# Optimization experiments

Hardware: AMD Instinct MI355X
Metric: run time of the kernel (lower is better)

The kernel has to match this reference:

```python
import math
import jax
import jax.numpy as jnp
from jax import lax
import numpy as np


D_MODEL = 1024
BATCH = 8
SEQ = 4096
DEPTH = 2

CHUNK = 64
N_BRANCH = 4
BRANCH_W = 512
SGU_BLOCK = 128
SGU_GROUPS = 4
SGU_GW = BRANCH_W // SGU_GROUPS
LRU_W = BRANCH_W
LRU_HEADS = 8
LRU_HD = LRU_W // LRU_HEADS
LRU_CONV = 4
LRU_C = 8.0
GDN_HEADS = 4
GDN_DK = 128
GDN_DV = 128
GDN_CONV = 4
POOL_WINDOWS = (2, 4, 8, 16)
POOL_GROUPS = 4
POOL_GW = BRANCH_W // POOL_GROUPS
D_FF = 2816
EPS = 1e-6
IN_SIZES = (BRANCH_W, BRANCH_W, LRU_W, LRU_W, GDN_HEADS * GDN_DK, GDN_HEADS * GDN_DK,
            GDN_HEADS * GDN_DV, GDN_HEADS * GDN_DV, GDN_HEADS, GDN_HEADS, BRANCH_W,
            N_BRANCH * D_MODEL)
P_IN = sum(IN_SIZES)


F32 = jnp.float32


def rms_norm(x, g):
    xf = x.astype(F32)
    y = xf * lax.rsqrt(jnp.mean(xf * xf, axis=-1, keepdims=True) + EPS)
    return (y * g.astype(F32)).astype(x.dtype)


def swiglu(h, wg, wu, wd):
    a = jnp.einsum('bsd,df->bsf', h, wg)
    b = jnp.einsum('bsd,df->bsf', h, wu)
    return jnp.einsum('bsf,fd->bsd', jax.nn.silu(a) * b, wd)


def causal_dwconv(x, w):
    K = w.shape[0]
    S = x.shape[1]
    xp = jnp.pad(x, ((0, 0), (K - 1, 0), (0, 0)))
    y = xp[:, 0:S] * w[0]
    for k in range(1, K):
        y = y + xp[:, k:k + S] * w[k]
    return y


def l2norm(t):
    return t * lax.rsqrt(jnp.sum(t * t, axis=-1, keepdims=True) + EPS)


def sgu_mixer(u, v, ln_g, ln_b, w_s, b_s):
    B, S, _ = u.shape
    u = jax.nn.gelu(u)
    vf = jax.nn.gelu(v).astype(F32)
    mu = jnp.mean(vf, axis=-1, keepdims=True)
    var = jnp.mean(jnp.square(vf - mu), axis=-1, keepdims=True)
    vn = (vf - mu) * lax.rsqrt(var + EPS) * ln_g.astype(F32) + ln_b.astype(F32)
    n = S // SGU_BLOCK
    vb = vn.reshape(B, n, SGU_BLOCK, SGU_GROUPS, SGU_GW)
    pos_chunk = jnp.arange(SGU_BLOCK) // CHUNK
    mask = pos_chunk[:, None] >= pos_chunk[None, :]
    w = jnp.where(mask[None], w_s.astype(F32), 0.0)
    mixed = jnp.einsum('gij,bnjgc->bnigc', w, vb) + b_s.astype(F32).T[None, None, :, :, None]
    return u * mixed.reshape(B, S, BRANCH_W).astype(u.dtype)


def rglru_mixer(xb, gate, conv_w, conv_b, wa, ba, wx, bx, lam):
    B, S, _ = xb.shape
    xc = (causal_dwconv(xb, conv_w) + conv_b).astype(F32)
    xh = xc.reshape(B, S, LRU_HEADS, LRU_HD)
    r = jax.nn.sigmoid(jnp.einsum('bshi,hij->bshj', xh, wa.astype(F32)).reshape(B, S, LRU_W) + ba.astype(F32))
    i = jax.nn.sigmoid(jnp.einsum('bshi,hij->bshj', xh, wx.astype(F32)).reshape(B, S, LRU_W) + bx.astype(F32))
    log_a = -LRU_C * r * jax.nn.softplus(-lam.astype(F32))
    a = jnp.exp(log_a)
    mult = jnp.sqrt(-jnp.expm1(2.0 * log_a))
    b = mult * (i * xc)

    def combine(left, right):
        a1, b1 = left
        a2, b2 = right
        return a1 * a2, a2 * b1 + b2

    _, h = lax.associative_scan(combine, (a, b), axis=1)
    return (h * jax.nn.gelu(gate.astype(F32))).astype(xb.dtype)


def gated_deltanet_mixer(q, k, v, z, beta_pre, alpha_pre, conv_w, a_log, dt_bias, norm_g):
    B, S, _ = q.shape
    H, C = GDN_HEADS, CHUNK
    n = S // C
    qkv = jax.nn.silu(causal_dwconv(jnp.concatenate([q, k, v], axis=-1), conv_w)).astype(F32)
    q, k, v = jnp.split(qkv, [H * GDN_DK, 2 * H * GDN_DK], axis=-1)
    q = l2norm(q.reshape(B, S, H, GDN_DK)) * (GDN_DK ** -0.5)
    k = l2norm(k.reshape(B, S, H, GDN_DK))
    v = v.reshape(B, S, H, GDN_DV)
    beta = jax.nn.sigmoid(beta_pre.astype(F32))
    g = -jnp.exp(a_log.astype(F32)) * jax.nn.softplus(alpha_pre.astype(F32) + dt_bias.astype(F32))

    def chunks(t):
        t = t.reshape((B, n, C, H) + t.shape[3:])
        return jnp.moveaxis(t, 3, 1)

    qc, kc, vc = chunks(q), chunks(k), chunks(v)
    bc, gc = chunks(beta), chunks(g)
    gcum = jnp.cumsum(gc, axis=-1)
    idx = jnp.arange(C)
    incl = idx[:, None] >= idx[None, :]
    strict = idx[:, None] > idx[None, :]
    decay = jnp.exp(jnp.where(incl, gcum[..., :, None] - gcum[..., None, :], -jnp.inf))
    kb = kc * bc[..., None]
    a_mat = jnp.where(strict, jnp.einsum('bhnid,bhnjd->bhnij', kb, kc) * decay, 0.0)
    eye = jnp.eye(C, dtype=F32)
    t_mat = lax.linalg.triangular_solve(eye + a_mat, jnp.broadcast_to(eye, a_mat.shape),
                                        left_side=True, lower=True, unit_diagonal=True)
    u = jnp.einsum('bhnij,bhnjd->bhnid', t_mat, vc * bc[..., None])
    w = jnp.einsum('bhnij,bhnjd->bhnid', t_mat, kb * jnp.exp(gcum)[..., None])
    attn = jnp.where(incl, jnp.einsum('bhnid,bhnjd->bhnij', qc, kc) * decay, 0.0)

    def step(state, inp):
        q_i, k_i, u_i, w_i, g_i, attn_i = inp
        v_new = u_i - jnp.einsum('bhcd,bhde->bhce', w_i, state)
        o = (jnp.einsum('bhcd,bhde->bhce', q_i * jnp.exp(g_i)[..., None], state)
             + jnp.einsum('bhij,bhje->bhie', attn_i, v_new))
        g_last = g_i[..., -1]
        state = (state * jnp.exp(g_last)[..., None, None]
                 + jnp.einsum('bhcd,bhce->bhde', k_i * jnp.exp(g_last[..., None] - g_i)[..., None], v_new))
        return state, o

    xs = tuple(jnp.moveaxis(t, 2, 0) for t in (qc, kc, u, w, gcum, attn))
    state0 = jnp.zeros((B, H, GDN_DK, GDN_DV), F32)
    _, o = lax.scan(step, state0, xs)
    o = jnp.transpose(o, (1, 0, 3, 2, 4)).reshape(B, S, H, GDN_DV)
    o = o * lax.rsqrt(jnp.mean(o * o, axis=-1, keepdims=True) + EPS) * norm_g.astype(F32)
    o = o * jax.nn.silu(z.astype(F32).reshape(B, S, H, GDN_DV))
    return o.reshape(B, S, H * GDN_DV).astype(z.dtype)


def pool_mixer(xd, w_pool, scale):
    B, S, _ = xd.shape
    xf = xd.astype(F32).reshape(B, S, POOL_GROUPS, POOL_GW)
    cs = jnp.cumsum(xf, axis=1)
    t = jnp.arange(S)
    outs = []
    for gi, win in enumerate(POOL_WINDOWS):
        c = cs[:, :, gi]
        prev = jnp.pad(c, ((0, 0), (win, 0), (0, 0)))[:, :S]
        cnt = jnp.minimum(t + 1, win).astype(F32)[None, :, None]
        outs.append((c - prev) / cnt - xf[:, :, gi])
    pooled = jnp.stack(outs, axis=2)
    y = jnp.einsum('bsgc,gcd->bsgd', pooled, w_pool.astype(F32)).reshape(B, S, BRANCH_W)
    return (y * scale.astype(F32)).astype(xd.dtype)


def setup_inputs(seed: int = 0) -> dict:
    key = jax.random.key(seed)
    ks = iter(jax.random.split(key, 40))
    L, D = DEPTH, D_MODEL

    def nrm(shape, scale):
        return jax.random.normal(next(ks), shape, F32) * scale

    def gain(shape):
        return 1.0 + 0.02 * jax.random.normal(next(ks), shape, F32)

    x = jax.random.normal(next(ks), (BATCH, SEQ, D), F32)
    ff1_norm = gain((L, D))
    ff1_wg = nrm((L, D, D_FF), D ** -0.5)
    ff1_wu = nrm((L, D, D_FF), D ** -0.5)
    ff1_wd = nrm((L, D_FF, D), D_FF ** -0.5)
    mix_norm = gain((L, D))
    w_in = nrm((L, D, P_IN), D ** -0.5)
    sgu_ln_g = gain((L, BRANCH_W))
    sgu_ln_b = nrm((L, BRANCH_W), 0.02)
    sgu_w = nrm((L, SGU_GROUPS, SGU_BLOCK, SGU_BLOCK), 0.5 * SGU_BLOCK ** -0.5)
    sgu_b = 1.0 + nrm((L, SGU_GROUPS, SGU_BLOCK), 0.1)
    lru_conv_w = nrm((L, LRU_CONV, LRU_W), LRU_CONV ** -0.5)
    lru_conv_b = nrm((L, LRU_W), 0.02)
    lru_wa = nrm((L, LRU_HEADS, LRU_HD, LRU_HD), LRU_HD ** -0.5)
    lru_ba = nrm((L, LRU_W), 0.02)
    lru_wx = nrm((L, LRU_HEADS, LRU_HD, LRU_HD), LRU_HD ** -0.5)
    lru_bx = nrm((L, LRU_W), 0.02)
    a_c = jax.random.uniform(next(ks), (L, LRU_W), F32, minval=0.9, maxval=0.999)
    a_base = a_c ** (1.0 / LRU_C)
    lru_lambda = jnp.log(a_base) - jnp.log1p(-a_base)
    gdn_conv_w = nrm((L, GDN_CONV, GDN_HEADS * (2 * GDN_DK + GDN_DV)), GDN_CONV ** -0.5)
    gdn_a_log = jnp.log(jax.random.uniform(next(ks), (L, GDN_HEADS), F32, minval=1.0, maxval=16.0))
    lo, hi = math.log(1e-3), math.log(1e-1)
    dt = jnp.exp(jax.random.uniform(next(ks), (L, GDN_HEADS), F32) * (hi - lo) + lo)
    gdn_dt_bias = dt + jnp.log(-jnp.expm1(-dt))
    gdn_norm_g = gain((L, GDN_DV))
    pool_w = nrm((L, POOL_GROUPS, POOL_GW, POOL_GW), POOL_GW ** -0.5)
    pool_scale = 1.0 + nrm((L, BRANCH_W), 0.1)
    w_branch = nrm((L, N_BRANCH, BRANCH_W, D), BRANCH_W ** -0.5)
    w_out = nrm((L, D, D), D ** -0.5)
    ff2_norm = gain((L, D))
    ff2_wg = nrm((L, D, D_FF), D ** -0.5)
    ff2_wu = nrm((L, D, D_FF), D ** -0.5)
    ff2_wd = nrm((L, D_FF, D), D_FF ** -0.5)
    final_norm = gain((D,))
    return {'x': x, 'ff1_norm': ff1_norm, 'ff1_wg': ff1_wg, 'ff1_wu': ff1_wu, 'ff1_wd': ff1_wd,
            'mix_norm': mix_norm, 'w_in': w_in, 'sgu_ln_g': sgu_ln_g, 'sgu_ln_b': sgu_ln_b,
            'sgu_w': sgu_w, 'sgu_b': sgu_b, 'lru_conv_w': lru_conv_w, 'lru_conv_b': lru_conv_b,
            'lru_wa': lru_wa, 'lru_ba': lru_ba, 'lru_wx': lru_wx, 'lru_bx': lru_bx,
            'lru_lambda': lru_lambda, 'gdn_conv_w': gdn_conv_w, 'gdn_a_log': gdn_a_log,
            'gdn_dt_bias': gdn_dt_bias, 'gdn_norm_g': gdn_norm_g, 'pool_w': pool_w,
            'pool_scale': pool_scale, 'w_branch': w_branch, 'w_out': w_out,
            'ff2_norm': ff2_norm, 'ff2_wg': ff2_wg, 'ff2_wu': ff2_wu, 'ff2_wd': ff2_wd,
            'final_norm': final_norm}


def reference(x, ff1_norm, ff1_wg, ff1_wu, ff1_wd, mix_norm, w_in, sgu_ln_g, sgu_ln_b,
              sgu_w, sgu_b, lru_conv_w, lru_conv_b, lru_wa, lru_ba, lru_wx, lru_bx,
              lru_lambda, gdn_conv_w, gdn_a_log, gdn_dt_bias, gdn_norm_g, pool_w,
              pool_scale, w_branch, w_out, ff2_norm, ff2_wg, ff2_wu, ff2_wd, final_norm):
    B, S, _ = x.shape
    split_at = np.cumsum(IN_SIZES)[:-1].tolist()
    for l in range(DEPTH):
        x = x + 0.5 * swiglu(rms_norm(x, ff1_norm[l]), ff1_wg[l], ff1_wu[l], ff1_wd[l])
        h = rms_norm(x, mix_norm[l])
        proj = jnp.einsum('bsd,dp->bsp', h, w_in[l])
        (a_u, a_v, b_x, b_g, c_q, c_k, c_v, c_z, c_beta, c_alpha, d_x,
         gate_pre) = jnp.split(proj, split_at, axis=-1)
        y_a = sgu_mixer(a_u, a_v, sgu_ln_g[l], sgu_ln_b[l], sgu_w[l], sgu_b[l])
        y_b = rglru_mixer(b_x, b_g, lru_conv_w[l], lru_conv_b[l], lru_wa[l], lru_ba[l],
                          lru_wx[l], lru_bx[l], lru_lambda[l])
        y_c = gated_deltanet_mixer(c_q, c_k, c_v, c_z, c_beta, c_alpha, gdn_conv_w[l],
                                   gdn_a_log[l], gdn_dt_bias[l], gdn_norm_g[l])
        y_d = pool_mixer(d_x, pool_w[l], pool_scale[l])
        ys = jnp.stack([y_a, y_b, y_c, y_d], axis=2)
        br = jnp.einsum('bsgc,gcd->bsgd', ys, w_branch[l])
        gates = jax.nn.sigmoid(gate_pre.astype(F32)).astype(x.dtype).reshape(B, S, N_BRANCH, D_MODEL)
        merged = jnp.sum(gates * br, axis=2)
# ... rest of the reference not shown
```

## Files before the change

### kernel.hip

```cpp
#include <hip/hip_runtime.h>
#include <hip/hip_cooperative_groups.h>
#include <cstdio>
namespace cg = cooperative_groups;

#ifndef MULTI_LAUNCH
#define MULTI_LAUNCH 0
#endif

#ifndef PH_MASK
#define PH_MASK 0xFFFFF
#endif
#define PHON(k) if constexpr ((PH_MASK >> (k)) & 1)
#define LAS __attribute__((address_space(3)))
typedef unsigned short bf16_t;
typedef short bf16x8 __attribute__((ext_vector_type(8)));
typedef short bf16x4 __attribute__((ext_vector_type(4)));
typedef float f32x4 __attribute__((ext_vector_type(4)));
typedef unsigned u32x4 __attribute__((ext_vector_type(4)));
typedef unsigned u32x2 __attribute__((ext_vector_type(2)));

constexpr int T = 32768, D = 1024, DFF = 2816, NSLAB = 2, TS = T / NSLAB, SEQ = 4096, PW = 8960, PIN = 8712;
constexpr int PC_AU = 0, PC_AV = 512, PC_BX = 1024, PC_BG = 1536, PC_CQ = 2048, PC_CK = 2560, PC_CV = 3072, PC_CZ = 3584, PC_DX = 4096, PC_GATE = 4608, PC_AB = 8704;
constexpr float EPS = 1e-6f;
constexpr int NTHR = 512;
// ... 6 lines not shown
constexpr size_t WS_WOUT = WS_WB + (size_t)4 * 1024 * 512 * 2;
constexpr size_t WS_WGU2 = WS_WOUT + (size_t)1024 * 1024 * 2;
constexpr size_t WS_WD2 = WS_WGU2 + (size_t)5632 * 1024 * 2;
constexpr size_t WS_WAXT = WS_WD2 + (size_t)1024 * 2816 * 2;
constexpr size_t WS_PWT = WS_WAXT + 131072;
constexpr size_t WS_PROJ = WS_PWT + 131072;
constexpr size_t WS_H = WS_PROJ + (size_t)TS * PW * 2;
constexpr size_t WS_YS = WS_H + (size_t)T * D * 2;
constexpr size_t WS_AB = WS_YS + (size_t)4 * TS * 512 * 2;
constexpr size_t WS_HALO = WS_AB + (size_t)TS * 8 * 4;
constexpr size_t WS_AEND = WS_HALO + (size_t)(TS / 64) * 3 * 1536 * 2;
constexpr size_t WS_HEND = WS_AEND + (size_t)(TS / 64) * 512 * 4;
constexpr size_t WS_CARRY = WS_HEND + (size_t)(TS / 64) * 512 * 4;
constexpr size_t WS_EDEC = WS_CARRY + (size_t)(TS / 64) * 512 * 4;
constexpr size_t WS_BAR = WS_EDEC + 4096;
constexpr size_t WS_END = WS_BAR + 16384;

struct Params { const float* in[31]; float* out; unsigned char* ws; int ph_lo, ph_hi; };

__device__ __forceinline__ int ltid() { int t = threadIdx.x; asm volatile("" : "+v"(t)); return t; }
__device__ __forceinline__ int lbid() { int t = blockIdx.x; asm volatile("" : "+s"(t)); return t; }
__device__ __forceinline__ int lgdim() { int t = gridDim.x; asm volatile("" : "+s"(t)); return t; }
__device__ __forceinline__ int zz() { int z; asm volatile("s_mov_b32 %0, 0" : "=s"(z)); return z; }
template <class P> __device__ __forceinline__ P* lptr(P* q) { asm volatile("" : "+s"(q)); return q; }
__device__ __forceinline__ float bf2f(unsigned short b) { return __uint_as_float(((unsigned)b) << 16); }
__device__ __forceinline__ unsigned cvt_pk_bf16(float lo, float hi) { unsigned r; asm("v_cvt_pk_bf16_f32 %0, %1, %2" : "=v"(r) : "v"(lo), "v"(hi)); return r; }
__device__ __forceinline__ unsigned short f2bf(float f) { return (unsigned short)(cvt_pk_bf16(f, 0.f) & 0xffffu); }
__device__ __forceinline__ float lo_bf(unsigned w) { return __uint_as_float(w << 16); }
__device__ __forceinline__ float hi_bf(unsigned w) { return __uint_as_float(w & 0xffff0000u); }
__device__ __forceinline__ float sigmoidf_(float x) { return 1.0f / (1.0f + __expf(-x)); }
__device__ __forceinline__ float siluf_(float x) { return x / (1.0f + __expf(-x)); }
// ... 177 lines not shown
        const bool last = (u.g == 3);
#pragma unroll
        for (int ai = 0; ai < 2; ++ai)
#pragma unroll
            for (int m = 0; m < 4; ++m) {
                const int row = row0 + ai * HALF + m * 16;
                const bf16_t* gp = P + (size_t)row * PW + PC_GATE + u.g * D + col0;
#pragma unroll
                for (int bj = 0; bj < 2; ++bj) {
                    const u32x4 g0 = *(const u32x4*)(gp + bj * HALF);
                    float f[8];
                    if (!last) {
                        const u32x4 g1 = *(const u32x4*)(gp + D + bj * HALF);
#pragma unroll
                        for (int q = 0; q < 4; ++q) {
                            f[2 * q] = (1.0f + __expf(-lo_bf(g1[q]))) / (1.0f + __expf(-lo_bf(g0[q])));
                            f[2 * q + 1] = (1.0f + __expf(-hi_bf(g1[q]))) / (1.0f + __expf(-hi_bf(g0[q])));
                        }
                    } else {
#pragma unroll
                        for (int q = 0; q < 4; ++q) { f[2 * q] = 1.0f / (1.0f + __expf(-lo_bf(g0[q]))); f[2 * q + 1] = 1.0f / (1.0f + __expf(-hi_bf(g0[q]))); }
                    }
#pragma unroll
                    for (int n = 0; n < 2; ++n)
#pragma unroll
                        for (int j = 0; j < 4; ++j) acc[ai][bj][m][n][j] *= f[n * 4 + j];
                    if (last) {
                        const f32x4 v0 = acc[ai][bj][m][0], v1 = acc[ai][bj][m][1];
                        u32x4 w; w.x = cvt_pk_bf16(v0[0], v0[1]); w.y = cvt_pk_bf16(v0[2], v0[3]); w.z = cvt_pk_bf16(v1[0], v1[1]); w.w = cvt_pk_bf16(v1[2], v1[3]);
                        *(u32x4*)(O + (size_t)row * D + col0 + bj * HALF) = w;
                    }
                    __builtin_amdgcn_sched_barrier(0);
                }
            }
    }
};
// ... 251 lines not shown
        const int k = tt + 16;
        const int cnt = min(pos0 + tt + 1, WIN);
        Al[tt * 520 + c] = f2bf(s / (float)cnt - xv[k]);
        if (tt < 63) s += xv[k + 1] - xv[k + 1 - WIN];
    }
}
__device__ __forceinline__ void pool_tile(LAS unsigned char* lds, const Params& p, int l, const bf16_t* proj, bf16_t* yd, bf16_t* halo, const bf16_t* pwt, int tile) {
    const int tid = ltid(), wid = tid >> 6, lane = tid & 63, fr = lane & 15, fq = lane >> 4;
    const int t0 = tile * 64, pos0 = t0 % SEQ;
    LAS bf16_t* Al = (LAS bf16_t*)lds;
    {
        const int c = tid, g = wid >> 1;
        const bf16_t* xcol = proj + (size_t)t0 * PW + PC_DX + c;
        if (g == 0) pool_rows<2>(Al, xcol, c, pos0); else if (g == 1) pool_rows<4>(Al, xcol, c, pos0); else if (g == 2) pool_rows<8>(Al, xcol, c, pos0); else pool_rows<16>(Al, xcol, c, pos0);
    }
    if ((tile + 1) % 64 != 0) {
        for (int e = tid; e < 4608; e += NTHR) { const int r = e / 1536, cc = e % 1536; halo[((size_t)(tile + 1) * 3 + r) * 1536 + cc] = proj[(size_t)(t0 + 61 + r) * PW + PC_CQ + cc]; }
    }
    __syncthreads();
    {
        const int g = wid >> 1, nh = wid & 1;
        f32x4 acc[4][4];
#pragma unroll
        for (int m = 0; m < 4; ++m)
#pragma unroll
            for (int n = 0; n < 4; ++n) acc[m][n] = (f32x4){0.f, 0.f, 0.f, 0.f};
#pragma unroll
        for (int ks = 0; ks < 4; ++ks) {
            bf16x8 bfr[4];
#pragma unroll
            for (int n = 0; n < 4; ++n) bfr[n] = *(const bf16x8*)(pwt + ((size_t)(g * 128 + (nh * 4 + n) * 16 + fr)) * 128 + ks * 32 + fq * 8);
#pragma unroll
            for (int m = 0; m < 4; ++m) { const bf16x8 af = *(const LAS bf16x8*)(Al + (m * 16 + fr) * 520 + g * 128 + ks * 32 + fq * 8);
// ... 54 lines not shown
            h = a * h + sqrtf(om) * ig * xc[tt]; Ap *= a;
            if (mode) { const float gt = bf2f(*gcol); gcol += PW; *ycol = f2bf(h * geluf_(gt)); ycol += 512; }
        }
        __syncthreads();
    }
    if (!mode) { Aend[(size_t)tile * 512 + c] = Ap; Hend[(size_t)tile * 512 + c] = h; }
}
__device__ __forceinline__ void lru_carry(const float* Aend, const float* Hend, float* carry) {
    const int gid = lbid() * NTHR + ltid();
    if (gid < (TS / SEQ) * 512) {
        const int bl = gid >> 9, c = gid & 511; float h = 0.f;
        for (int n = 0; n < 64; ++n) { const size_t o = (size_t)(bl * 64 + n) * 512 + c; carry[o] = h; h = Aend[o] * h + Hend[o]; }
    }
}

__device__ __forceinline__ void gdn_prep(LAS unsigned char* lds, const Params& p, int l, bf16_t* proj, const float* AB, const bf16_t* halo, float* edec, int item) {
    const int tid = ltid(), wid = tid >> 6, lane = tid & 63, fr = lane & 15, fq = lane >> 4;
    const int bl = item >> 8, n = (item & 255) >> 2, hh = item & 3, ch = bl * 64 + n, t0 = ch * 64;
    LAS bf16_t* Kl = (LAS bf16_t*)lds;
    LAS bf16_t* Ql = (LAS bf16_t*)(lds + 17408);
    LAS float* RHS = (LAS float*)(lds + 34816);
    LAS float* Am = (LAS float*)(lds + 100352);
    LAS float* gc = (LAS float*)(lds + 116736);
    LAS float* bt = (LAS float*)(lds + 116992);
    const int t = tid >> 3, d0 = (tid & 7) * 16;
    float qkv[3][16];
#pragma unroll
    for (int sec = 0; sec < 3; ++sec) {
        const int colh = sec * 512 + hh * 128 + d0;
        float a[16];
#pragma unroll
        for (int e = 0; e < 16; ++e) a[e] = 0.f;
#pragma unroll
        for (int k = 0; k < 4; ++k) {
            const int tt = t - 3 + k;
            const bf16_t* src = nullptr;
            if (tt >= 0) src = proj + (size_t)(t0 + tt) * PW + PC_CQ + colh; else if (n > 0) src = halo + ((size_t)ch * 3 + (tt + 3)) * 1536 + colh;
            if (src) {
                const u32x4 w0 = *(const u32x4*)src, w1 = *(const u32x4*)(src + 8);
                const float* cw = p.in[zz() + 18] + ((size_t)l * 4 + k) * 1536 + colh;
#pragma unroll
                for (int q = 0; q < 4; ++q) { const f32x4 c4 = *(const f32x4*)(cw + q * 4);
                    const unsigned wa = (q < 2) ? w0[2 * q] : w1[2 * q - 4], wb = (q < 2) ? w0[2 * q + 1] : w1[2 * q - 3];
                    a[q * 4 + 0] += c4[0] * lo_bf(wa); a[q * 4 + 1] += c4[1] * hi_bf(wa); a[q * 4 + 2] += c4[2] * lo_bf(wb); a[q * 4 + 3] += c4[3] * hi_bf(wb); }
            }
        }
#pragma unroll
        for (int e = 0; e < 16; ++e) qkv[sec][e] = siluf_(a[e]);
    }
    {
        float sq = 0.f, sk = 0.f;
#pragma unroll
// ... 6 lines not shown
        for (int e = 0; e < 16; e += 2) { *(LAS unsigned*)(Ql + t * 136 + d0 + e) = cvt_pk_bf16(qkv[0][e], qkv[0][e + 1]); *(LAS unsigned*)(Kl + t * 136 + d0 + e) = cvt_pk_bf16(qkv[1][e], qkv[1][e + 1]); }
    }
    if (wid == 0) {
        const float al = AB[(size_t)(t0 + lane) * 8 + 4 + hh], be = AB[(size_t)(t0 + lane) * 8 + hh];
        float gv = -__expf(p.in[zz() + 19][l * 4 + hh]) * softplusf_(al + p.in[zz() + 20][l * 4 + hh]);
#pragma unroll
        for (int o = 1; o < 64; o <<= 1) { const float u = __shfl_up(gv, o); if (lane >= o) gv += u; }
        gc[lane] = gv; bt[lane] = sigmoidf_(be);
        if (lane == 63) edec[item] = __expf(gv);
    }
    __syncthreads();
    {
        const float bet = bt[t], gct = gc[t], eg = __expf(gct), ekd = __expf(gc[63] - gct);
#pragma unroll
        for (int e = 0; e < 16; ++e) { RHS[t * 256 + d0 + e] = qkv[2][e] * bet; RHS[t * 256 + 128 + d0 + e] = qkv[1][e] * bet * eg; }
        bf16_t* qdst = proj + (size_t)(t0 + t) * PW + PC_CQ + hh * 128 + d0;
        u32x4 w0, w1;
        w0.x = cvt_pk_bf16(qkv[0][0] * eg, qkv[0][1] * eg); w0.y = cvt_pk_bf16(qkv[0][2] * eg, qkv[0][3] * eg); w0.z = cvt_pk_bf16(qkv[0][4] * eg, qkv[0][5] * eg); w0.w = cvt_pk_bf16(qkv[0][6] * eg, qkv[0][7] * eg);
        w1.x = cvt_pk_bf16(qkv[0][8] * eg, qkv[0][9] * eg); w1.y = cvt_pk_bf16(qkv[0][10] * eg, qkv[0][11] * eg); w1.z = cvt_pk_bf16(qkv[0][12] * eg, qkv[0][13] * eg); w1.w = cvt_pk_bf16(qkv[0][14] * eg, qkv[0][15] * eg);
        *(u32x4*)qdst = w0; *(u32x4*)(qdst + 8) = w1;
#pragma unroll
        for (int e = 0; e < 16; ++e) qkv[1][e] *= ekd;
    }
    {
        const int it = wid & 3, which = wid >> 2;
        LAS bf16_t* Xi = which ? Ql : Kl;
        bf16x8 af[4];
#pragma unroll
        for (int ks = 0; ks < 4; ++ks) af[ks] = *(const LAS bf16x8*)(Xi + (it * 16 + fr) * 136 + ks * 32 + fq * 8);
        const int i = it * 16 + fr; const float gci = gc[i], bti = bt[i];
#pragma unroll
        for (int jt = 0; jt < 4; ++jt) {
            f32x4 acc = (f32x4){0.f, 0.f, 0.f, 0.f};
#pragma unroll
            for (int ks = 0; ks < 4; ++ks) { const bf16x8 bf = *(const LAS bf16x8*)(Kl + (jt * 16 + fr) * 136 + ks * 32 + fq * 8); acc = __builtin_amdgcn_mfma_f32_16x16x32_bf16(bf, af[ks], acc, 0, 0, 0); }
            float v[4];
#pragma unroll
            for (int jj = 0; jj < 4; ++jj) { const int j = jt * 16 + fq * 4 + jj; const float dec = (i >= j) ? __expf(gci - gc[j]) : 0.f;
                v[jj] = which ? acc[jj] * dec : ((i > j) ? bti * acc[jj] * dec : 0.f); }
            if (which) { u32x2 o; o.x = cvt_pk_bf16(v[0], v[1]); o.y = cvt_pk_bf16(v[2], v[3]); *(u32x2*)(proj + (size_t)(t0 + i) * PW + PC_AV + hh * 64 + jt * 16 + fq * 4) = o; }
            else *(LAS f32x4*)(Am + i * 64 + jt * 16 + fq * 4) = (f32x4){v[0], v[1], v[2], v[3]};
        }
    }
    __syncthreads();
    {
        LAS bf16_t* KDT = Ql;
#pragma unroll
        for (int e = 0; e < 16; ++e) KDT[(d0 + e) * 68 + t] = f2bf(qkv[1][e]);
    }
    if (tid < 256) {
        float x[64];
        int lz; asm volatile("v_mov_b32 %0, 0" : "=v"(lz));
        const LAS float* Amz = Am + lz;
#pragma unroll
        for (int i = 0; i < 64; ++i) x[i] = 0.f;
#pragma unroll
        for (int i = 0; i < 64; ++i) {
            float s = RHS[i * 256 + tid];
#pragma unroll
            for (int j4 = 0; j4 < (i + 3) / 4; ++j4) { const f32x4 a4 = *(const LAS f32x4*)(Amz + i * 64 + j4 * 4);
                s -= a4[0] * x[j4 * 4]; s -= a4[1] * x[j4 * 4 + 1]; s -= a4[2] * x[j4 * 4 + 2]; s -= a4[3] * x[j4 * 4 + 3]; }
            x[i] = s; RHS[i * 256 + tid] = s;
        }
    }
    __syncthreads();
    {
        const int seg = tid & 7;
        const LAS float* xr = RHS + t * 256 + seg * 32;
        bf16_t* dst = proj + (size_t)(t0 + t) * PW + ((seg < 4) ? (PC_CV + hh * 128 + seg * 32) : (PC_AU + hh * 128 + (seg - 4) * 32));
#pragma unroll
        for (int q = 0; q < 4; ++q) { const f32x4 a = *(const LAS f32x4*)(xr + q * 8), b = *(const LAS f32x4*)(xr + q * 8 + 4);
            u32x4 w; w.x = cvt_pk_bf16(a[0], a[1]); w.y = cvt_pk_bf16(a[2], a[3]); w.z = cvt_pk_bf16(b[0], b[1]); w.w = cvt_pk_bf16(b[2], b[3]); *(u32x4*)(dst + q * 8) = w; }
        const LAS bf16_t* kr = Ql + (2 * t + (seg >> 2)) * 68 + (seg & 3) * 16;
        const u32x2 k0 = *(const LAS u32x2*)kr, k1 = *(const LAS u32x2*)(kr + 4), k2 = *(const LAS u32x2*)(kr + 8), k3 = *(const LAS u32x2*)(kr + 12);
        bf16_t* kdst = proj + (size_t)(t0 + t) * PW + PC_CK + hh * 128 + seg * 16;
        *(u32x4*)kdst = (u32x4){k0.x, k0.y, k1.x, k1.y}; *(u32x4*)(kdst + 8) = (u32x4){k2.x, k2.y, k3.x, k3.y};
    }
    __syncthreads();
}

__device__ __forceinline__ void gdn_scan(LAS unsigned char* lds, const bf16_t* proj, float* oraw, const float* edec, int chain) {
    const int tid = ltid(), wid = tid >> 6, lane = tid & 63, fr = lane & 15, fq = lane >> 4;
    const int bl = chain >> 5, hh = (chain >> 3) & 3, es = chain & 7, e0 = es * 16;
    constexpr int BUF = 64512, O_W = 0, O_Q = 17408, O_KT = 34816, O_AT = 53248, O_U = 62464;
    int soff[8], doff[8]; bool act[8];
#pragma unroll
    for (int s = 0; s < 8; ++s) {
        const int idx = tid + NTHR * s; act[s] = true;
        if (idx < 1024) { const int row = idx >> 4, pc = idx & 15; soff[s] = row * PW + PC_AU + hh * 128 + pc * 8; doff[s] = O_W + (row * 136 + pc * 8) * 2; }
        else if (idx < 2048) { const int i2 = idx - 1024, row = i2 >> 4, pc = i2 & 15; soff[s] = row * PW + PC_CQ + hh * 128 + pc * 8; doff[s] = O_Q + (row * 136 + pc * 8) * 2; }
        else if (idx < 3072) { const int i2 = idx - 2048, row = i2 >> 4, pc = i2 & 15; soff[s] = row * PW + PC_CK + hh * 128 + pc * 8; doff[s] = O_KT + ((2 * row + (pc >> 3)) * 72 + (pc & 7) * 8) * 2; }
        else if (idx < 3584) { const int i2 = idx - 3072, row = i2 >> 3, pc = i2 & 7; soff[s] = row * PW + PC_AV + hh * 64 + pc * 8; doff[s] = O_AT + (row * 72 + pc * 8) * 2; }
        else if (idx < 3712) { const int i2 = idx - 3584, row = i2 >> 1, pc = i2 & 1; soff[s] = row * PW + PC_CV + hh * 128 + e0 + pc * 8; doff[s] = O_U + (row * 16 + pc * 8) * 2; }
        else { act[s] = false; soff[s] = 0; doff[s] = 0; }
    }
    u32x4 stg[8];
    const bf16_t* base0 = proj + (size_t)(bl * 64) * 64 * PW;
#pragma unroll
    for (int s = 0; s < 8; ++s) if (act[s]) stg[s] = *(const u32x4*)(base0 + soff[s]);
#pragma unroll
    for (int s = 0; s < 8; ++s) if (act[s]) *(LAS u32x4*)(lds + doff[s]) = stg[s];
    __syncthreads();
    f32x4 Sacc[8];
#pragma unroll
    for (int d = 0; d < 8; ++d) Sacc[d] = (f32x4){0.f, 0.f, 0.f, 0.f};
    for (int n = 0; n < 64; ++n) {
        const int t0 = (bl * 64 + n) * 64;
        if (n + 1 < 64) { const bf16_t* bn = proj + (size_t)(t0 + 64) * PW;
#pragma unroll
            for (int s = 0; s < 8; ++s) if (act[s]) stg[s] = *(const u32x4*)(bn + soff[s]); }
        if (wid == 0) {
            LAS unsigned char* B = lds + (n & 1) * BUF;
            const float dec = edec[bl * 256 + n * 4 + hh];
            bf16x8 sb[4];
#pragma unroll
            for (int kt = 0; kt < 4; ++kt) { u32x4 w; w.x = cvt_pk_bf16(Sacc[2 * kt][0], Sacc[2 * kt][1]); w.y = cvt_pk_bf16(Sacc[2 * kt][2], Sacc[2 * kt][3]);
                w.z = cvt_pk_bf16(Sacc[2 * kt + 1][0], Sacc[2 * kt + 1][1]); w.w = cvt_pk_bf16(Sacc[2 * kt + 1][2], Sacc[2 * kt + 1][3]); sb[kt] = __builtin_bit_cast(bf16x8, w); }
            f32x4 WS[4], OS[4];
#pragma unroll
            for (int m = 0; m < 4; ++m) { WS[m] = (f32x4){0.f, 0.f, 0.f, 0.f}; OS[m] = (f32x4){0.f, 0.f, 0.f, 0.f}; }
#pragma unroll
            for (int kt = 0; kt < 4; ++kt)
#pragma unroll
                for (int m = 0; m < 4; ++m) {
                    const LAS unsigned char* wp = B + O_W + ((m * 16 + fr) * 136 + kt * 32 + fq * 4) * 2; const LAS unsigned char* qp = B + O_Q + ((m * 16 + fr) * 136 + kt * 32 + fq * 4) * 2;
                    u32x4 wa; { const u32x2 lo = *(const LAS u32x2*)wp, hi = *(const LAS u32x2*)(wp + 32); wa.x = lo.x; wa.y = lo.y; wa.z = hi.x; wa.w = hi.y; }
                    u32x4 qa; { const u32x2 lo = *(const LAS u32x2*)qp, hi = *(const LAS u32x2*)(qp + 32); qa.x = lo.x; qa.y = lo.y; qa.z = hi.x; qa.w = hi.y; }
                    WS[m] = __builtin_amdgcn_mfma_f32_16x16x32_bf16(__builtin_bit_cast(bf16x8, wa), sb[kt], WS[m], 0, 0, 0);
                    OS[m] = __builtin_amdgcn_mfma_f32_16x16x32_bf16(__builtin_bit_cast(bf16x8, qa), sb[kt], OS[m], 0, 0, 0);
                }
#pragma unroll
            for (int m = 0; m < 4; ++m)
#pragma unroll
                for (int jj = 0; jj < 4; ++jj) WS[m][jj] = bf2f(*(const LAS bf16_t*)(B + O_U + ((m * 16 + fq * 4 + jj) * 16 + fr) * 2)) - WS[m][jj];
            bf16x8 vb[2];
#pragma unroll
            for (int kc = 0; kc < 2; ++kc) { u32x4 w; w.x = cvt_pk_bf16(WS[2 * kc][0], WS[2 * kc][1]); w.y = cvt_pk_bf16(WS[2 * kc][2], WS[2 * kc][3]);
                w.z = cvt_pk_bf16(WS[2 * kc + 1][0], WS[2 * kc + 1][1]); w.w = cvt_pk_bf16(WS[2 * kc + 1][2], WS[2 * kc + 1][3]); vb[kc] = __builtin_bit_cast(bf16x8, w); }
#pragma unroll
            for (int d = 0; d < 8; ++d) Sacc[d] *= dec;
#pragma unroll
            for (int kc = 0; kc < 2; ++kc) {
#pragma unroll
                for (int m = 0; m < 4; ++m) { const LAS unsigned char* ap = B + O_AT + ((m * 16 + fr) * 72 + kc * 32 + fq * 4) * 2;
                    u32x4 a; { const u32x2 lo = *(const LAS u32x2*)ap, hi = *(const LAS u32x2*)(ap + 32); a.x = lo.x; a.y = lo.y; a.z = hi.x; a.w = hi.y; }
                    OS[m] = __builtin_amdgcn_mfma_f32_16x16x32_bf16(__builtin_bit_cast(bf16x8, a), vb[kc], OS[m], 0, 0, 0); }
#pragma unroll
                for (int d = 0; d < 8; ++d) { const LAS unsigned char* kp = B + O_KT + ((d * 16 + fr) * 72 + kc * 32 + fq * 4) * 2;
                    u32x4 a; { const u32x2 lo = *(const LAS u32x2*)kp, hi = *(const LAS u32x2*)(kp + 32); a.x = lo.x; a.y = lo.y; a.z = hi.x; a.w = hi.y; }
                    Sacc[d] = __builtin_amdgcn_mfma_f32_16x16x32_bf16(__builtin_bit_cast(bf16x8, a), vb[kc], Sacc[d], 0, 0, 0); }
            }
#pragma unroll
            for (int m = 0; m < 4; ++m)
#pragma unroll
                for (int jj = 0; jj < 4; ++jj) oraw[(size_t)(t0 + m * 16 + fq * 4 + jj) * 512 + hh * 128 + e0 + fr] = OS[m][jj];
        }
        if (n + 1 < 64) { LAS unsigned char* Bn = lds + ((n + 1) & 1) * BUF;
#pragma unroll
            for (int s = 0; s < 8; ++s) if (act[s]) *(LAS u32x4*)(Bn + doff[s]) = stg[s]; }
        __syncthreads();
    }
}
__device__ __forceinline__ void gdn_out(const Params& p, int l, const float* oraw, const bf16_t* proj, bf16_t* yc) {
    const int tid = ltid(), sub = tid & 15;
    const float* ng = p.in[zz() + 21] + l * 128 + sub * 8;
    const f32x4 g0 = *(const f32x4*)ng, g1 = *(const f32x4*)(ng + 4);
    for (int rowi = lbid() * 32 + (tid >> 4); rowi < TS * 4; rowi += lgdim() * 32) {
        const int t = rowi >> 2, hh = rowi & 3;
        const float* op = oraw + (size_t)t * 512 + hh * 128 + sub * 8;
        const f32x4 o0 = *(const f32x4*)op, o1 = *(const f32x4*)(op + 4);
        float ss = (o0[0] * o0[0] + o0[1] * o0[1]) + (o0[2] * o0[2] + o0[3] * o0[3]) + (o1[0] * o1[0] + o1[1] * o1[1]) + (o1[2] * o1[2] + o1[3] * o1[3]);
        ss += __shfl_xor(ss, 1); ss += __shfl_xor(ss, 2); ss += __shfl_xor(ss, 4); ss += __shfl_xor(ss, 8);
        const float rs = rsqrtf(ss * (1.0f / 128.0f) + EPS);
        const u32x4 z = *(const u32x4*)(proj + (size_t)t * PW + PC_CZ + hh * 128 + sub * 8);
// ... 28 lines not shown
    if (r == 0) { PHON(1) convert_layer(lds, p, l); PHON(0) rms_rows_bf16(xcur, p.in[zz() + 1] + l * D, hbuf, T); return; }
    if (r == 1 || r == 20) { PHON(2) ph_gemm_swiglu(lds, hbuf, (const bf16_t*)(ws + (r == 1 ? WS_WGU1 : WS_WGU2)), act); return; }
    if (r == 2 || r == 21) { PHON(3) ph_gemm_resid(lds, act, (const bf16_t*)(ws + (r == 2 ? WS_WD1 : WS_WD2)), T, DFF, (r == 2) ? xcur : lptr(p.out), lptr(p.out), 0.5f); return; }
    if (r == 19) { rms_rows_bf16(lptr(p.out), p.in[zz() + 26] + l * D, hbuf, T); return; }
    const int slab = (r - 3) >> 3, q = (r - 3) & 7;
    float* xs = lptr(p.out) + (size_t)slab * TS * D;
    switch (q) {
    case 0: rms_rows_bf16(xs, p.in[zz() + 5] + l * D, hslab, TS); break;
    case 1: PHON(4) ph_gemm_proj(lds, hslab, (const bf16_t*)(ws + WS_WIN), proj, AB); break;
    case 2:
        PHON(5) for (int t = c; t < (TS / 128) * 4; t += G) sgu_tile(lds, p, l, proj, ys, t);
        PHON(6) for (int t = c; t < TS / 64; t += G) pool_tile(lds, p, l, proj, ys + (size_t)3 * TS * 512, halo, pwt, t);
        PHON(7) for (int t = c; t < TS / 64; t += G) lru_tile(lds, p, l, proj, nullptr, waxt, Aend, Hend, carry, t, 0);
        break;
    case 3:
        PHON(8) for (int it = c; it < (TS / 64) * 4; it += G) gdn_prep(lds, p, l, proj, AB, halo, edec, it);
        lru_carry(Aend, Hend, carry);
        break;
    case 4:
        PHON(9) if (c < 128 || G < 256) { for (int ch = c; ch < 128; ch += G) gdn_scan(lds, proj, oraw, edec, ch); }
        PHON(10) if (G >= 256) { if (c >= 128) for (int t = c - 128; t < TS / 64; t += G - 128) lru_tile(lds, p, l, proj, ys + (size_t)TS * 512, waxt, Aend, Hend, carry, t, 1); }
        else { for (int t = c; t < TS / 64; t += G) lru_tile(lds, p, l, proj, ys + (size_t)TS * 512, waxt, Aend, Hend, carry, t, 1); }
        break;
    case 5: PHON(11) gdn_out(p, l, oraw, proj, ys + (size_t)2 * TS * 512); break;
    case 6: PHON(12) ph_gemm_branch(lds, ys, (const bf16_t*)(ws + WS_WB), proj, merged); break;
    default: PHON(13) ph_gemm_resid(lds, merged, (const bf16_t*)(ws + WS_WOUT), TS, D, xs, xs, 1.0f); break;
    }
}

extern __shared__ __attribute__((aligned(16))) unsigned char smem_dyn[];

#ifndef DUP_TYPE
#define DUP_TYPE -1
#endif
__device__ __forceinline__ int phase_type(int ph) {
// ... 48 lines not shown
```

Baseline: 7.279 ms.

## Restructure GDN chunk scan into split-wave pipeline with compact staging buffers

The gated DeltaNet prep now writes its transformed q, k, u, w and A tiles into dedicated compact workspace arrays instead of overwriting columns of the wide projection buffer. This removes the separate halo copy in the pooling tile, since prep can read the original conv inputs directly. The sequential chunk scan is split across waves. Wave 0 computes the state update, wave 1 computes outputs from the previous state via an LDS handoff, and the remaining waves prefetch two chunks ahead into double-buffered LDS. This shortens the serial critical path per chunk at the cost of extra workspace, an extra barrier per step and more LDS traffic. Sigmoid-ratio divides in the branch GEMM epilogue are also replaced with hardware reciprocals.

```diff
diff --git a/kernel.hip b/kernel.hip
--- a/kernel.hip
+++ b/kernel.hip
@@ -44,7 +44,13 @@
 constexpr size_t WS_CARRY = WS_HEND + (size_t)(TS / 64) * 512 * 4;
 constexpr size_t WS_EDEC = WS_CARRY + (size_t)(TS / 64) * 512 * 4;
 constexpr size_t WS_BAR = WS_EDEC + 4096;
-constexpr size_t WS_END = WS_BAR + 16384;
+constexpr size_t WS_GDQ = WS_H + (size_t)TS * D * 2;
+constexpr size_t WS_GDK = WS_GDQ + (size_t)TS * 512 * 2;
+constexpr size_t WS_GDU = WS_BAR + 16384;
+constexpr size_t WS_GDW = WS_GDU + (size_t)TS * 512 * 2;
+constexpr size_t WS_GDA = WS_GDW + (size_t)TS * 512 * 2;
+constexpr size_t WS_END = WS_GDA + (size_t)TS * 256 * 2;
+static_assert(WS_END <= (size_t)512 * 1024 * 1024, "workspace budget");
 
 struct Params { const float* in[31]; float* out; unsigned char* ws; int ph_lo, ph_hi; };
 
@@ -252,12 +258,12 @@
                         const u32x4 g1 = *(const u32x4*)(gp + D + bj * HALF);
 #pragma unroll
                         for (int q = 0; q < 4; ++q) {
-                            f[2 * q] = (1.0f + __expf(-lo_bf(g1[q]))) / (1.0f + __expf(-lo_bf(g0[q])));
-                            f[2 * q + 1] = (1.0f + __expf(-hi_bf(g1[q]))) / (1.0f + __expf(-hi_bf(g0[q])));
+                            f[2 * q] = (1.0f + __expf(-lo_bf(g1[q]))) * __builtin_amdgcn_rcpf(1.0f + __expf(-lo_bf(g0[q])));
+                            f[2 * q + 1] = (1.0f + __expf(-hi_bf(g1[q]))) * __builtin_amdgcn_rcpf(1.0f + __expf(-hi_bf(g0[q])));
                         }
                     } else {
 #pragma unroll
-                        for (int q = 0; q < 4; ++q) { f[2 * q] = 1.0f / (1.0f + __expf(-lo_bf(g0[q]))); f[2 * q + 1] = 1.0f / (1.0f + __expf(-hi_bf(g0[q]))); }
+                        for (int q = 0; q < 4; ++q) { f[2 * q] = __builtin_amdgcn_rcpf(1.0f + __expf(-lo_bf(g0[q]))); f[2 * q + 1] = __builtin_amdgcn_rcpf(1.0f + __expf(-hi_bf(g0[q]))); }
                     }
 #pragma unroll
                     for (int n = 0; n < 2; ++n)
@@ -539,9 +545,6 @@
         const bf16_t* xcol = proj + (size_t)t0 * PW + PC_DX + c;
         if (g == 0) pool_rows<2>(Al, xcol, c, pos0); else if (g == 1) pool_rows<4>(Al, xcol, c, pos0); else if (g == 2) pool_rows<8>(Al, xcol, c, pos0); else pool_rows<16>(Al, xcol, c, pos0);
     }
-    if ((tile + 1) % 64 != 0) {
-        for (int e = tid; e < 4608; e += NTHR) { const int r = e / 1536, cc = e % 1536; halo[((size_t)(tile + 1) * 3 + r) * 1536 + cc] = proj[(size_t)(t0 + 61 + r) * PW + PC_CQ + cc]; }
-    }
     __syncthreads();
     {
         const int g = wid >> 1, nh = wid & 1;
@@ -626,7 +629,7 @@
     }
 }
 
-__device__ __forceinline__ void gdn_prep(LAS unsigned char* lds, const Params& p, int l, bf16_t* proj, const float* AB, const bf16_t* halo, float* edec, int item) {
+__device__ __forceinline__ void gdn_prep(LAS unsigned char* lds, const Params& p, int l, const bf16_t* proj, const float* AB, bf16_t* GQ, bf16_t* GK, bf16_t* GU, bf16_t* GW, bf16_t* GA, float* edec, int item) {
     const int tid = ltid(), wid = tid >> 6, lane = tid & 63, fr = lane & 15, fq = lane >> 4;
     const int bl = item >> 8, n = (item & 255) >> 2, hh = item & 3, ch = bl * 64 + n, t0 = ch * 64;
     LAS bf16_t* Kl = (LAS bf16_t*)lds;
@@ -647,7 +650,7 @@
         for (int k = 0; k < 4; ++k) {
             const int tt = t - 3 + k;
             const bf16_t* src = nullptr;
-            if (tt >= 0) src = proj + (size_t)(t0 + tt) * PW + PC_CQ + colh; else if (n > 0) src = halo + ((size_t)ch * 3 + (tt + 3)) * 1536 + colh;
+            if (tt >= 0 || n > 0) src = proj + (long)(t0 + tt) * PW + PC_CQ + colh;
             if (src) {
                 const u32x4 w0 = *(const u32x4*)src, w1 = *(const u32x4*)(src + 8);
                 const float* cw = p.in[zz() + 18] + ((size_t)l * 4 + k) * 1536 + colh;
@@ -684,7 +687,7 @@
         const float bet = bt[t], gct = gc[t], eg = __expf(gct), ekd = __expf(gc[63] - gct);
 #pragma unroll
         for (int e = 0; e < 16; ++e) { RHS[t * 256 + d0 + e] = qkv[2][e] * bet; RHS[t * 256 + 128 + d0 + e] = qkv[1][e] * bet * eg; }
-        bf16_t* qdst = proj + (size_t)(t0 + t) * PW + PC_CQ + hh * 128 + d0;
+        bf16_t* qdst = GQ + (size_t)(t0 + t) * 512 + hh * 128 + d0;
         u32x4 w0, w1;
         w0.x = cvt_pk_bf16(qkv[0][0] * eg, qkv[0][1] * eg); w0.y = cvt_pk_bf16(qkv[0][2] * eg, qkv[0][3] * eg); w0.z = cvt_pk_bf16(qkv[0][4] * eg, qkv[0][5] * eg); w0.w = cvt_pk_bf16(qkv[0][6] * eg, qkv[0][7] * eg);
         w1.x = cvt_pk_bf16(qkv[0][8] * eg, qkv[0][9] * eg); w1.y = cvt_pk_bf16(qkv[0][10] * eg, qkv[0][11] * eg); w1.z = cvt_pk_bf16(qkv[0][12] * eg, qkv[0][13] * eg); w1.w = cvt_pk_bf16(qkv[0][14] * eg, qkv[0][15] * eg);
@@ -708,7 +711,7 @@
 #pragma unroll
             for (int jj = 0; jj < 4; ++jj) { const int j = jt * 16 + fq * 4 + jj; const float dec = (i >= j) ? __expf(gci - gc[j]) : 0.f;
                 v[jj] = which ? acc[jj] * dec : ((i > j) ? bti * acc[jj] * dec : 0.f); }
-            if (which) { u32x2 o; o.x = cvt_pk_bf16(v[0], v[1]); o.y = cvt_pk_bf16(v[2], v[3]); *(u32x2*)(proj + (size_t)(t0 + i) * PW + PC_AV + hh * 64 + jt * 16 + fq * 4) = o; }
+            if (which) { u32x2 o; o.x = cvt_pk_bf16(v[0], v[1]); o.y = cvt_pk_bf16(v[2], v[3]); *(u32x2*)(GA + (size_t)(t0 + i) * 256 + hh * 64 + jt * 16 + fq * 4) = o; }
             else *(LAS f32x4*)(Am + i * 64 + jt * 16 + fq * 4) = (f32x4){v[0], v[1], v[2], v[3]};
         }
     }
@@ -737,97 +740,134 @@
     {
         const int seg = tid & 7;
         const LAS float* xr = RHS + t * 256 + seg * 32;
-        bf16_t* dst = proj + (size_t)(t0 + t) * PW + ((seg < 4) ? (PC_CV + hh * 128 + seg * 32) : (PC_AU + hh * 128 + (seg - 4) * 32));
+        bf16_t* dst = ((seg < 4) ? GU : GW) + (size_t)(t0 + t) * 512 + hh * 128 + (seg & 3) * 32;
 #pragma unroll
         for (int q = 0; q < 4; ++q) { const f32x4 a = *(const LAS f32x4*)(xr + q * 8), b = *(const LAS f32x4*)(xr + q * 8 + 4);
             u32x4 w; w.x = cvt_pk_bf16(a[0], a[1]); w.y = cvt_pk_bf16(a[2], a[3]); w.z = cvt_pk_bf16(b[0], b[1]); w.w = cvt_pk_bf16(b[2], b[3]); *(u32x4*)(dst + q * 8) = w; }
         const LAS bf16_t* kr = Ql + (2 * t + (seg >> 2)) * 68 + (seg & 3) * 16;
         const u32x2 k0 = *(const LAS u32x2*)kr, k1 = *(const LAS u32x2*)(kr + 4), k2 = *(const LAS u32x2*)(kr + 8), k3 = *(const LAS u32x2*)(kr + 12);
-        bf16_t* kdst = proj + (size_t)(t0 + t) * PW + PC_CK + hh * 128 + seg * 16;
+        bf16_t* kdst = GK + (size_t)(t0 + t) * 512 + hh * 128 + seg * 16;
         *(u32x4*)kdst = (u32x4){k0.x, k0.y, k1.x, k1.y}; *(u32x4*)(kdst + 8) = (u32x4){k2.x, k2.y, k3.x, k3.y};
     }
     __syncthreads();
 }
 
-__device__ __forceinline__ void gdn_scan(LAS unsigned char* lds, const bf16_t* proj, float* oraw, const float* edec, int chain) {
-    const int tid = ltid(), wid = tid >> 6, lane = tid & 63, fr = lane & 15, fq = lane >> 4;
+__device__ __forceinline__ void gdn_scan(LAS unsigned char* lds, const unsigned char* ws, float* oraw, const float* edec, int chain) {
+    const int tid = ltid(), wid = __builtin_amdgcn_readfirstlane(tid >> 6), lane = tid & 63, fr = lane & 15, fq = lane >> 4;
     const int bl = chain >> 5, hh = (chain >> 3) & 3, es = chain & 7, e0 = es * 16;
-    constexpr int BUF = 64512, O_W = 0, O_Q = 17408, O_KT = 34816, O_AT = 53248, O_U = 62464;
-    int soff[8], doff[8]; bool act[8];
-#pragma unroll
-    for (int s = 0; s < 8; ++s) {
-        const int idx = tid + NTHR * s; act[s] = true;
-        if (idx < 1024) { const int row = idx >> 4, pc = idx & 15; soff[s] = row * PW + PC_AU + hh * 128 + pc * 8; doff[s] = O_W + (row * 136 + pc * 8) * 2; }
-        else if (idx < 2048) { const int i2 = idx - 1024, row = i2 >> 4, pc = i2 & 15; soff[s] = row * PW + PC_CQ + hh * 128 + pc * 8; doff[s] = O_Q + (row * 136 + pc * 8) * 2; }
-        else if (idx < 3072) { const int i2 = idx - 2048, row = i2 >> 4, pc = i2 & 15; soff[s] = row * PW + PC_CK + hh * 128 + pc * 8; doff[s] = O_KT + ((2 * row + (pc >> 3)) * 72 + (pc & 7) * 8) * 2; }
-        else if (idx < 3584) { const int i2 = idx - 3072, row = i2 >> 3, pc = i2 & 7; soff[s] = row * PW + PC_AV + hh * 64 + pc * 8; doff[s] = O_AT + (row * 72 + pc * 8) * 2; }
-        else if (idx < 3712) { const int i2 = idx - 3584, row = i2 >> 1, pc = i2 & 1; soff[s] = row * PW + PC_CV + hh * 128 + e0 + pc * 8; doff[s] = O_U + (row * 16 + pc * 8) * 2; }
-        else { act[s] = false; soff[s] = 0; doff[s] = 0; }
-    }
-    u32x4 stg[8];
-    const bf16_t* base0 = proj + (size_t)(bl * 64) * 64 * PW;
-#pragma unroll
-    for (int s = 0; s < 8; ++s) if (act[s]) stg[s] = *(const u32x4*)(base0 + soff[s]);
-#pragma unroll
-    for (int s = 0; s < 8; ++s) if (act[s]) *(LAS u32x4*)(lds + doff[s]) = stg[s];
-    __syncthreads();
+    constexpr int BUF = 64512, O_W = 0, O_Q = 17408, O_KT = 34816, O_AT = 53248, O_U = 62464, O_PS = 2 * BUF, O_PV = 2 * BUF + 4096;
+    const unsigned rb = (unsigned)(bl * 64) * 64u;
+    const bool stager = (wid >= 2);
+    int soff[10], doff[10];
+    {
+        const int sid = tid - 128;
+#pragma unroll
+        for (int s = 0; s < 10; ++s) {
+            int idx = sid + 384 * s; if (idx >= 3712) idx -= 128;
+            if (!stager) { soff[s] = 0; doff[s] = 0; }
+            else if (idx < 1024) { const int row = idx >> 4, pc = idx & 15; soff[s] = (int)(WS_GDW + ((size_t)(rb + row) * 512 + hh * 128 + pc * 8) * 2); doff[s] = O_W + (row * 136 + pc * 8) * 2; }
+            else if (idx < 2048) { const int i2 = idx - 1024, row = i2 >> 4, pc = i2 & 15; soff[s] = (int)(WS_GDQ + ((size_t)(rb + row) * 512 + hh * 128 + pc * 8) * 2); doff[s] = O_Q + (row * 136 + pc * 8) * 2; }
+            else if (idx < 3072) { const int i2 = idx - 2048, row = i2 >> 4, pc = i2 & 15; soff[s] = (int)(WS_GDK + ((size_t)(rb + row) * 512 + hh * 128 + pc * 8) * 2); doff[s] = O_KT + ((2 * row + (pc >> 3)) * 72 + (pc & 7) * 8) * 2; }
+            else if (idx < 3584) { const int i2 = idx - 3072, row = i2 >> 3, pc = i2 & 7; soff[s] = (int)(WS_GDA + ((size_t)(rb + row) * 256 + hh * 64 + pc * 8) * 2); doff[s] = O_AT + (row * 72 + pc * 8) * 2; }
+            else { const int i2 = idx - 3584, row = i2 >> 1, pc = i2 & 1; soff[s] = (int)(WS_GDU + ((size_t)(rb + row) * 512 + hh * 128 + e0 + pc * 8) * 2); doff[s] = O_U + (row * 16 + pc * 8) * 2; }
+        }
+    }
+    const unsigned step9 = (tid - 128 < 128) ? 32768u : 65536u;
+#define SSTEP(s) ((s) < 8 ? 65536u : ((s) == 8 ? 32768u : step9))
+    u32x4 stg[10];
+    if (stager) {
+#pragma unroll
+        for (int s = 0; s < 10; ++s) stg[s] = *(const u32x4*)(ws + (unsigned)soff[s]);
+#pragma unroll
+        for (int s = 0; s < 10; ++s) *(LAS u32x4*)(lds + doff[s]) = stg[s];
+#pragma unroll
+        for (int s = 0; s < 10; ++s) stg[s] = *(const u32x4*)(ws + (unsigned)soff[s] + SSTEP(s));
+    }
+    if (wid == 1) {
+#pragma unroll
+        for (int kt = 0; kt < 4; ++kt) *(LAS u32x4*)(lds + O_PS + kt * 1024 + lane * 16) = (u32x4){0u, 0u, 0u, 0u};
+    }
+    const float dv = edec[bl * 256 + lane * 4 + hh];
     f32x4 Sacc[8];
 #pragma unroll
     for (int d = 0; d < 8; ++d) Sacc[d] = (f32x4){0.f, 0.f, 0.f, 0.f};
+    __syncthreads();
     for (int n = 0; n < 64; ++n) {
+        const LAS unsigned char* B = lds + (n & 1) * BUF;
         const int t0 = (bl * 64 + n) * 64;
-        if (n + 1 < 64) { const bf16_t* bn = proj + (size_t)(t0 + 64) * PW;
-#pragma unroll
-            for (int s = 0; s < 8; ++s) if (act[s]) stg[s] = *(const u32x4*)(bn + soff[s]); }
+        f32x4 OS[4];
+        bf16x8 vb[2];
         if (wid == 0) {
-            LAS unsigned char* B = lds + (n & 1) * BUF;
-            const float dec = edec[bl * 256 + n * 4 + hh];
+            f32x4 WS[4];
             bf16x8 sb[4];
 #pragma unroll
             for (int kt = 0; kt < 4; ++kt) { u32x4 w; w.x = cvt_pk_bf16(Sacc[2 * kt][0], Sacc[2 * kt][1]); w.y = cvt_pk_bf16(Sacc[2 * kt][2], Sacc[2 * kt][3]);
                 w.z = cvt_pk_bf16(Sacc[2 * kt + 1][0], Sacc[2 * kt + 1][1]); w.w = cvt_pk_bf16(Sacc[2 * kt + 1][2], Sacc[2 * kt + 1][3]); sb[kt] = __builtin_bit_cast(bf16x8, w); }
-            f32x4 WS[4], OS[4];
-#pragma unroll
-            for (int m = 0; m < 4; ++m) { WS[m] = (f32x4){0.f, 0.f, 0.f, 0.f}; OS[m] = (f32x4){0.f, 0.f, 0.f, 0.f}; }
+#pragma unroll
+            for (int m = 0; m < 4; ++m) WS[m] = (f32x4){0.f, 0.f, 0.f, 0.f};
 #pragma unroll
             for (int kt = 0; kt < 4; ++kt)
 #pragma unroll
-                for (int m = 0; m < 4; ++m) {
-                    const LAS unsigned char* wp = B + O_W + ((m * 16 + fr) * 136 + kt * 32 + fq * 4) * 2; const LAS unsigned char* qp = B + O_Q + ((m * 16 + fr) * 136 + kt * 32 + fq * 4) * 2;
+                for (int m = 0; m < 4; ++m) { const LAS unsigned char* wp = B + O_W + ((m * 16 + fr) * 136 + kt * 32 + fq * 4) * 2;
                     u32x4 wa; { const u32x2 lo = *(const LAS u32x2*)wp, hi = *(const LAS u32x2*)(wp + 32); wa.x = lo.x; wa.y = lo.y; wa.z = hi.x; wa.w = hi.y; }
+                    WS[m] = __builtin_amdgcn_mfma_f32_16x16x32_bf16(__builtin_bit_cast(bf16x8, wa), sb[kt], WS[m], 0, 0, 0); }
+#pragma unroll
+            for (int m = 0; m < 4; ++m)
+#pragma unroll
+                for (int jj = 0; jj < 4; ++jj) WS[m][jj] = bf2f(*(const LAS bf16_t*)(B + O_U + ((m * 16 + fq * 4 + jj) * 16 + fr) * 2)) - WS[m][jj];
+#pragma unroll
+            for (int kc = 0; kc < 2; ++kc) { u32x4 w; w.x = cvt_pk_bf16(WS[2 * kc][0], WS[2 * kc][1]); w.y = cvt_pk_bf16(WS[2 * kc][2], WS[2 * kc][3]);
+                w.z = cvt_pk_bf16(WS[2 * kc + 1][0], WS[2 * kc + 1][1]); w.w = cvt_pk_bf16(WS[2 * kc + 1][2], WS[2 * kc + 1][3]); vb[kc] = __builtin_bit_cast(bf16x8, w);
+                *(LAS u32x4*)(lds + O_PV + kc * 1024 + lane * 16) = w; }
+        } else if (wid == 1) {
+#pragma unroll
+            for (int m = 0; m < 4; ++m) OS[m] = (f32x4){0.f, 0.f, 0.f, 0.f};
+#pragma unroll
+            for (int kt = 0; kt < 4; ++kt) {
+                const bf16x8 sbr = *(const LAS bf16x8*)(lds + O_PS + kt * 1024 + lane * 16);
+#pragma unroll
+                for (int m = 0; m < 4; ++m) { const LAS unsigned char* qp = B + O_Q + ((m * 16 + fr) * 136 + kt * 32 + fq * 4) * 2;
                     u32x4 qa; { const u32x2 lo = *(const LAS u32x2*)qp, hi = *(const LAS u32x2*)(qp + 32); qa.x = lo.x; qa.y = lo.y; qa.z = hi.x; qa.w = hi.y; }
-                    WS[m] = __builtin_amdgcn_mfma_f32_16x16x32_bf16(__builtin_bit_cast(bf16x8, wa), sb[kt], WS[m], 0, 0, 0);
-                    OS[m] = __builtin_amdgcn_mfma_f32_16x16x32_bf16(__builtin_bit_cast(bf16x8, qa), sb[kt], OS[m], 0, 0, 0);
-                }
-#pragma unroll
-            for (int m = 0; m < 4; ++m)
-#pragma unroll
-                for (int jj = 0; jj < 4; ++jj) WS[m][jj] = bf2f(*(const LAS bf16_t*)(B + O_U + ((m * 16 + fq * 4 + jj) * 16 + fr) * 2)) - WS[m][jj];
-            bf16x8 vb[2];
-#pragma unroll
-            for (int kc = 0; kc < 2; ++kc) { u32x4 w; w.x = cvt_pk_bf16(WS[2 * kc][0], WS[2 * kc][1]); w.y = cvt_pk_bf16(WS[2 * kc][2], WS[2 * kc][3]);
-                w.z = cvt_pk_bf16(WS[2 * kc + 1][0], WS[2 * kc + 1][1]); w.w = cvt_pk_bf16(WS[2 * kc + 1][2], WS[2 * kc + 1][3]); vb[kc] = __builtin_bit_cast(bf16x8, w); }
+                    OS[m] = __builtin_amdgcn_mfma_f32_16x16x32_bf16(__builtin_bit_cast(bf16x8, qa), sbr, OS[m], 0, 0, 0); }
+            }
+        }
+        __syncthreads();
+        if (wid == 0) {
+            const float dec = __shfl(dv, n);
 #pragma unroll
             for (int d = 0; d < 8; ++d) Sacc[d] *= dec;
 #pragma unroll
-            for (int kc = 0; kc < 2; ++kc) {
-#pragma unroll
-                for (int m = 0; m < 4; ++m) { const LAS unsigned char* ap = B + O_AT + ((m * 16 + fr) * 72 + kc * 32 + fq * 4) * 2;
-                    u32x4 a; { const u32x2 lo = *(const LAS u32x2*)ap, hi = *(const LAS u32x2*)(ap + 32); a.x = lo.x; a.y = lo.y; a.z = hi.x; a.w = hi.y; }
-                    OS[m] = __builtin_amdgcn_mfma_f32_16x16x32_bf16(__builtin_bit_cast(bf16x8, a), vb[kc], OS[m], 0, 0, 0); }
+            for (int kc = 0; kc < 2; ++kc)
 #pragma unroll
                 for (int d = 0; d < 8; ++d) { const LAS unsigned char* kp = B + O_KT + ((d * 16 + fr) * 72 + kc * 32 + fq * 4) * 2;
                     u32x4 a; { const u32x2 lo = *(const LAS u32x2*)kp, hi = *(const LAS u32x2*)(kp + 32); a.x = lo.x; a.y = lo.y; a.z = hi.x; a.w = hi.y; }
                     Sacc[d] = __builtin_amdgcn_mfma_f32_16x16x32_bf16(__builtin_bit_cast(bf16x8, a), vb[kc], Sacc[d], 0, 0, 0); }
+#pragma unroll
+            for (int kt = 0; kt < 4; ++kt) { u32x4 w; w.x = cvt_pk_bf16(Sacc[2 * kt][0], Sacc[2 * kt][1]); w.y = cvt_pk_bf16(Sacc[2 * kt][2], Sacc[2 * kt][3]);
+                w.z = cvt_pk_bf16(Sacc[2 * kt + 1][0], Sacc[2 * kt + 1][1]); w.w = cvt_pk_bf16(Sacc[2 * kt + 1][2], Sacc[2 * kt + 1][3]);
+                *(LAS u32x4*)(lds + O_PS + kt * 1024 + lane * 16) = w; }
+        } else if (wid == 1) {
+#pragma unroll
+            for (int kc = 0; kc < 2; ++kc) {
+                const bf16x8 vbr = *(const LAS bf16x8*)(lds + O_PV + kc * 1024 + lane * 16);
+#pragma unroll
+                for (int m = 0; m < 4; ++m) { const LAS unsigned char* ap = B + O_AT + ((m * 16 + fr) * 72 + kc * 32 + fq * 4) * 2;
+                    u32x4 a; { const u32x2 lo = *(const LAS u32x2*)ap, hi = *(const LAS u32x2*)(ap + 32); a.x = lo.x; a.y = lo.y; a.z = hi.x; a.w = hi.y; }
+                    OS[m] = __builtin_amdgcn_mfma_f32_16x16x32_bf16(__builtin_bit_cast(bf16x8, a), vbr, OS[m], 0, 0, 0); }
             }
+            float* op = oraw + (size_t)(t0 + fq * 4) * 512 + hh * 128 + e0 + fr;
 #pragma unroll
             for (int m = 0; m < 4; ++m)
 #pragma unroll
-                for (int jj = 0; jj < 4; ++jj) oraw[(size_t)(t0 + m * 16 + fq * 4 + jj) * 512 + hh * 128 + e0 + fr] = OS[m][jj];
-        }
-        if (n + 1 < 64) { LAS unsigned char* Bn = lds + ((n + 1) & 1) * BUF;
-#pragma unroll
-            for (int s = 0; s < 8; ++s) if (act[s]) *(LAS u32x4*)(Bn + doff[s]) = stg[s]; }
+                for (int jj = 0; jj < 4; ++jj) op[(size_t)(m * 16 + jj) * 512] = OS[m][jj];
+        } else if (stager) {
+            if (n + 1 < 64) { LAS unsigned char* Bn = lds + ((n + 1) & 1) * BUF;
+#pragma unroll
+                for (int s = 0; s < 10; ++s) *(LAS u32x4*)(Bn + doff[s]) = stg[s]; }
+            if (n + 2 < 64) {
+#pragma unroll
+                for (int s = 0; s < 10; ++s) stg[s] = *(const u32x4*)(ws + (unsigned)soff[s] + (unsigned)(n + 2) * SSTEP(s)); }
+        }
         __syncthreads();
     }
 }
@@ -886,11 +926,11 @@
         PHON(7) for (int t = c; t < TS / 64; t += G) lru_tile(lds, p, l, proj, nullptr, waxt, Aend, Hend, carry, t, 0);
         break;
     case 3:
-        PHON(8) for (int it = c; it < (TS / 64) * 4; it += G) gdn_prep(lds, p, l, proj, AB, halo, edec, it);
+        PHON(8) for (int it = c; it < (TS / 64) * 4; it += G) gdn_prep(lds, p, l, proj, AB, (bf16_t*)(ws + WS_GDQ), (bf16_t*)(ws + WS_GDK), (bf16_t*)(ws + WS_GDU), (bf16_t*)(ws + WS_GDW), (bf16_t*)(ws + WS_GDA), edec, it);
         lru_carry(Aend, Hend, carry);
         break;
     case 4:
-        PHON(9) if (c < 128 || G < 256) { for (int ch = c; ch < 128; ch += G) gdn_scan(lds, proj, oraw, edec, ch); }
+        PHON(9) if (c < 128 || G < 256) { for (int ch = c; ch < 128; ch += G) gdn_scan(lds, ws, oraw, edec, ch); }
         PHON(10) if (G >= 256) { if (c >= 128) for (int t = c - 128; t < TS / 64; t += G - 128) lru_tile(lds, p, l, proj, ys + (size_t)TS * 512, waxt, Aend, Hend, carry, t, 1); }
         else { for (int t = c; t < TS / 64; t += G) lru_tile(lds, p, l, proj, ys + (size_t)TS * 512, waxt, Aend, Hend, carry, t, 1); }
         break;
```

Result: faster. 6.815 ms (-6.4%).
